# Kernel tuning notes

Hardware: AMD Instinct MI355X
Metric: run time of the kernel (lower is better)

The kernel has to match this reference:

```python
"""Hybrid decoder block with parallel head groups (Hymba-style integration).

One layer, over all SEQ positions at once:
  h = x + 1/2 * SwiGLU_1(RMSNorm(h))                        (macaron half-step FFN, before mixing)
  u = RMSNorm(h); proj = u @ W_in                           (one combined input projection)
     columns -> [HGRN2 group: q | f | i | g] [short-conv group: B | C | v]
     HGRN2 group : 8 heads x 128, gated linear recurrence with state expansion, chunkwise, causal
     conv group  : y = B * conv_w3(C * v), depthwise causal width-3 convolution, 8 channel groups
  h = h + W_out(concat(groupnorm outputs))                  (one output projection)
  h = h + 1/2 * SwiGLU_2(RMSNorm(h))                        (macaron half-step FFN, after mixing)
  h = h + sigmoid(RMSNorm(h) @ W_pg) * (p[i] @ W_pe)        (per-layer input embedding)
  y = RMSNorm_final(h)
Inputs : x (BATCH, SEQ, D_MODEL), p (DEPTH, BATCH, SEQ, 256), parameters stacked over DEPTH.
Output : (BATCH, SEQ, D_MODEL).
"""
import jax, jax.numpy as jnp
from jax import lax

D_MODEL = 2048
BATCH = 4
SEQ = 2048
DEPTH = 1

PLE_DIM = 256
MIX_W = D_MODEL
HGRN_W = MIX_W // 2
CONV_W = MIX_W - HGRN_W
HGRN_HEAD_DIM = 128
HGRN_HEADS = HGRN_W // HGRN_HEAD_DIM
HGRN_CHUNK = 64
CONV_K = 3
CONV_GROUPS = 8
D_FF = 5632
EPS = 1e-6
MIX_IN = 4 * HGRN_W + 3 * CONV_W
SPLITS = [HGRN_W, 2 * HGRN_W, 3 * HGRN_W, 4 * HGRN_W,
          4 * HGRN_W + CONV_W, 4 * HGRN_W + 2 * CONV_W]


def rms_norm(x, g):
    xf = x.astype(jnp.float32)
    r = lax.rsqrt(jnp.mean(xf * xf, axis=-1, keepdims=True) + EPS)
    return (xf * r).astype(x.dtype) * g


def swiglu(x, w_gate, w_up, w_down):
    return (jax.nn.silu(x @ w_gate) * (x @ w_up)) @ w_down


def hgrn2_chunked(q, f_logit, v, lb):
    """HGRN2 recurrence. q, f_logit, v: (B, S, H, Dh); lb: (H, Dh) lower bound.
    f_t = lb + (1-lb) sigmoid(f_logit_t); k_t = 1 - f_t
    S_t = diag(f_t) S_{t-1} + k_t outer v_t ;  o_t = S_t^T silu(q_t)
    Chunkwise: intra-chunk masked pairwise decays, inter-chunk state carried by scan."""
    bsz, s, h, dh = q.shape
    nc = s // HGRN_CHUNK
    qf = jax.nn.silu(q.astype(jnp.float32))
    f = lb + (1.0 - lb) * jax.nn.sigmoid(f_logit.astype(jnp.float32))
    k = 1.0 - f
    log_f = jnp.log(f)
    vf = v.astype(jnp.float32)

    def to_chunks(a):
        return a.reshape(bsz, nc, HGRN_CHUNK, h, dh).transpose(1, 0, 3, 2, 4)

    qc, kc, vc, lc = to_chunks(qf), to_chunks(k), to_chunks(vf), to_chunks(log_f)
    bc = jnp.cumsum(lc, axis=-2)
    causal = jnp.tril(jnp.ones((HGRN_CHUNK, HGRN_CHUNK), dtype=bool))

    def step(state, xs):
        qx, kx, vx, bx = xs
        rel = bx[..., :, None, :] - bx[..., None, :, :]
        decay = jnp.exp(jnp.where(causal[:, :, None], rel, -jnp.inf))
        scores = jnp.einsum('bhtk,bhsk,bhtsk->bhts', qx, kx, decay)
        o = (jnp.einsum('bhts,bhsv->bhtv', scores, vx)
             + jnp.einsum('bhtk,bhkv->bhtv', qx * jnp.exp(bx), state))
        b_last = bx[..., -1:, :]
        state = (jnp.exp(b_last)[..., 0, :, None] * state
                 + jnp.einsum('bhsk,bhsv->bhkv', kx * jnp.exp(b_last - bx), vx))
        return state, o

    s0 = jnp.zeros((bsz, h, dh, dh), jnp.float32)
    _, o = lax.scan(step, s0, (qc, kc, vc, bc))
    return o.transpose(1, 0, 3, 2, 4).reshape(bsz, s, h, dh).astype(q.dtype)


def short_conv(b_gate, c_gate, v, w_conv):
    """y_t = B_t * sum_j w[j] * (C*v)_{t-2+j}, causal depthwise width-3. Inputs (B,S,Cw), w_conv (3,Cw)."""
    u = c_gate * v
    up = jnp.pad(u, ((0, 0), (CONV_K - 1, 0), (0, 0)))
    s = u.shape[1]
    y = w_conv[0] * up[:, 0:s] + w_conv[1] * up[:, 1:s + 1] + w_conv[2] * up[:, 2:s + 2]
    return b_gate * y


def setup_inputs(seed: int = 0) -> dict:
    key = jax.random.key(seed)
    ks = jax.random.split(key, 24)

    def w(k, shape, fan_in):
        return jax.random.normal(k, shape, jnp.float32) * (fan_in ** -0.5)

    def gain(k, shape):
        return 1.0 + 0.02 * jax.random.normal(k, shape, jnp.float32)

    return {
        "x": jax.random.normal(ks[0], (BATCH, SEQ, D_MODEL), jnp.float32),
        "p": jax.random.normal(ks[1], (DEPTH, BATCH, SEQ, PLE_DIM), jnp.float32),
        "norm_ffn1": gain(ks[2], (DEPTH, D_MODEL)),
        "ffn1_gate": w(ks[3], (DEPTH, D_MODEL, D_FF), D_MODEL),
        "ffn1_up": w(ks[4], (DEPTH, D_MODEL, D_FF), D_MODEL),
        "ffn1_down": w(ks[5], (DEPTH, D_FF, D_MODEL), D_FF),
        "norm_mix": gain(ks[6], (DEPTH, D_MODEL)),
        "w_in": w(ks[7], (DEPTH, D_MODEL, MIX_IN), D_MODEL),
        "conv_w": w(ks[8], (DEPTH, CONV_K, CONV_W), CONV_K),
        "hgrn_lb_logits": jax.random.normal(ks[9], (DEPTH + 1, HGRN_W), jnp.float32),
        "hgrn_norm": gain(ks[10], (DEPTH, HGRN_HEAD_DIM)),
        "conv_norm": gain(ks[11], (DEPTH, CONV_W)),
        "w_out": w(ks[12], (DEPTH, MIX_W, D_MODEL), MIX_W),
        "norm_ffn2": gain(ks[13], (DEPTH, D_MODEL)),
        "ffn2_gate": w(ks[14], (DEPTH, D_MODEL, D_FF), D_MODEL),
        "ffn2_up": w(ks[15], (DEPTH, D_MODEL, D_FF), D_MODEL),
        "ffn2_down": w(ks[16], (DEPTH, D_FF, D_MODEL), D_FF),
        "norm_ple": gain(ks[17], (DEPTH, D_MODEL)),
        "w_ple": w(ks[18], (DEPTH, PLE_DIM, D_MODEL), PLE_DIM),
        "w_ple_gate": w(ks[19], (DEPTH, D_MODEL, D_MODEL), D_MODEL),
        "norm_final": gain(ks[20], (D_MODEL,)),
    }


def reference(x, p, norm_ffn1, ffn1_gate, ffn1_up, ffn1_down, norm_mix, w_in, conv_w,
              hgrn_lb_logits, hgrn_norm, conv_norm, w_out, norm_ffn2, ffn2_gate, ffn2_up,
              ffn2_down, norm_ple, w_ple, w_ple_gate, norm_final):
    bsz, s, _ = x.shape
    lb_all = jnp.cumsum(jax.nn.softmax(hgrn_lb_logits.astype(jnp.float32), axis=0), axis=0)
    h = x
    for i in range(DEPTH):
        h = h + 0.5 * swiglu(rms_norm(h, norm_ffn1[i]), ffn1_gate[i], ffn1_up[i], ffn1_down[i])

        u = rms_norm(h, norm_mix[i])
        proj = u @ w_in[i]
        q, f_logit, v_h, g_h, b_c, c_c, v_c = jnp.split(proj, SPLITS, axis=-1)

        hd = (bsz, s, HGRN_HEADS, HGRN_HEAD_DIM)
        lb = lb_all[i].reshape(HGRN_HEADS, HGRN_HEAD_DIM)
        o_h = hgrn2_chunked(q.reshape(hd), f_logit.reshape(hd), v_h.reshape(hd), lb)
        o_h = rms_norm(o_h, hgrn_norm[i]) * jax.nn.silu(g_h.reshape(hd))
        o_h = o_h.reshape(bsz, s, HGRN_W)

        y_c = short_conv(b_c, c_c, v_c, conv_w[i])
        y_c = rms_norm(y_c.reshape(bsz, s, CONV_GROUPS, CONV_W // CONV_GROUPS),
                       conv_norm[i].reshape(CONV_GROUPS, CONV_W // CONV_GROUPS)).reshape(bsz, s, CONV_W)

        h = h + jnp.concatenate([o_h, y_c], axis=-1) @ w_out[i]

        h = h + 0.5 * swiglu(rms_norm(h, norm_ffn2[i]), ffn2_gate[i], ffn2_up[i], ffn2_down[i])

        gate = jax.nn.sigmoid(rms_norm(h, norm_ple[i]) @ w_ple_gate[i])
        h = h + gate * (p[i] @ w_ple[i])
    return rms_norm(h, norm_final)
```

## Files before the change

### kernel.hip

```cpp
#include <hip/hip_runtime.h>
#include <hip/hip_cooperative_groups.h>
#include <cstdio>
#include <cstdint>
namespace pg8 {
#define PG8_LAS __attribute__((address_space(3)))
typedef unsigned short bf16_t;
typedef short bf16x8 __attribute__((ext_vector_type(8)));
typedef float f32x4 __attribute__((ext_vector_type(4)));
typedef unsigned u32x4 __attribute__((ext_vector_type(4)));
constexpr int BM = 256, BK = 64, HALF = 128, HTB = HALF * BK * 2  , STAGE_BYTES = 8 * HTB, NXCD = 8, WGM = 8;

__host__ __device__ __forceinline__ int lds_byte(int r, int c) { const int st = (r >> 4) * 2 + (c >> 5), rr = r & 15, cc = c & 31, ob = rr * 64 + cc * 2; return st * 1024 + (ob ^ (((ob >> 9) & 1) << 5)); }
__host__ __device__ __forceinline__ void stage_rc(int b, int& R, int& C) { const int st = b / 1024, sb = b % 1024, swz = sb ^ (((sb >> 9) & 1) << 5); R = (st >> 1) * 16 + swz / 64; C = (st & 1) * 32 + (swz % 64) / 2; }
__host__ __device__ __forceinline__ int perm32(int rho) { const int n = rho >> 4, i = rho & 15; return 8 * (i >> 2) + 4 * n + (i & 3); }

struct Unit { int pm, pn; };
struct Gemm { const bf16_t* A; const bf16_t* Bt; int M, N, K; };

struct StaticOrder {
    int nM, nN, nwg, G, c;
    __host__ __device__ void init(int M, int N, int G_, int c_) { nM = M / BM; nN = N / BM; nwg = nM * nN; G = G_; c = c_; }
    __host__ __device__ bool next(int i, Unit& u) const {
        const long L = (long)i * G + c; if (L >= nwg) return false;
        int wgid = (int)L; { const int q = nwg / NXCD, r = nwg % NXCD, xcd = wgid % NXCD, off = wgid / NXCD; wgid = (xcd < r ? xcd * (q + 1) : r * (q + 1) + (xcd - r) * q) + off; }
// ... 185 lines not shown
                const int r = row0 + ai * 128 + m * 16; float sq = 0.f;
#pragma unroll
                for (int bj = 0; bj < 2; ++bj) {
                    const size_t off = (size_t)r * DM + col0 + bj * 128;
                    f32x4 v0 = *(const f32x4*)(R + off) + acc[ai][bj][m][0] * scale, v1 = *(const f32x4*)(R + off + 4) + acc[ai][bj][m][1] * scale;
                    *(f32x4*)(H + off) = v0; *(f32x4*)(H + off + 4) = v1;
                    u32x4 w; w.x = cvt_pk_bf16(v0[0], v0[1]); w.y = cvt_pk_bf16(v0[2], v0[3]); w.z = cvt_pk_bf16(v1[0], v1[1]); w.w = cvt_pk_bf16(v1[2], v1[3]);
                    *(u32x4*)(XB + off) = w;
                    sq += (v0[0] * v0[0] + v0[1] * v0[1]) + (v0[2] * v0[2] + v0[3] * v0[3]) + (v1[0] * v1[0] + v1[1] * v1[1]) + (v1[2] * v1[2] + v1[3] * v1[3]);
                }
                sq += __shfl_xor(sq, 16); sq += __shfl_xor(sq, 32);
                if (fq == 0) atomicAdd(ss_out + r, sq);
            }
    }
};
struct EpiMixIn {
    static constexpr bool PERM = true, AFTER_DRAIN = false;
    const float* ss; const float* lbl;
    bf16_t *QS, *UC; float* LF;
    __device__ __forceinline__ void operator()(const f32x4 (&acc)[2][2][4][2], const Unit& u, int wr, int wc, int fr, int fq) const {
        const int row0 = u.pm * 256 + wr * 64 + fr; const int sec = u.pn >> 2;
        if (u.pn >= 20) {
            const int col0 = (u.pn - 20) * 128 + wc * 32 + 8 * fq;
#pragma unroll
            for (int ai = 0; ai < 2; ++ai)
#pragma unroll
                for (int m = 0; m < 4; ++m) {
                    const int r = row0 + ai * 128 + m * 16; const float ri = rinv_of(ss[r]); const float ri2 = ri * ri;
                    float v[8];
#pragma unroll
                    for (int n = 0; n < 2; ++n)
#pragma unroll
                        for (int j = 0; j < 4; ++j) v[n * 4 + j] = acc[ai][0][m][n][j] * acc[ai][1][m][n][j] * ri2;
                    u32x4 w; w.x = cvt_pk_bf16(v[0], v[1]); w.y = cvt_pk_bf16(v[2], v[3]); w.z = cvt_pk_bf16(v[4], v[5]); w.w = cvt_pk_bf16(v[6], v[7]);
                    *(u32x4*)(UC + (size_t)r * CW + col0) = w;
                }
            return;
        }
        const int col0 = (u.pn & 3) * 256 + wc * 32 + 8 * fq;
        if (sec == 1) {
#pragma unroll
            for (int bj = 0; bj < 2; ++bj)
#pragma unroll
                for (int n = 0; n < 2; ++n) {
                    const int c = col0 + bj * 128 + 4 * n; const f32x4 l0 = *(const f32x4*)(lbl + c), l1 = *(const f32x4*)(lbl + 1024 + c);
                    f32x4 lb; lb[0] = fsigmoid(l0[0] - l1[0]); lb[1] = fsigmoid(l0[1] - l1[1]); lb[2] = fsigmoid(l0[2] - l1[2]); lb[3] = fsigmoid(l0[3] - l1[3]);
#pragma unroll
                    for (int ai = 0; ai < 2; ++ai)
#pragma unroll
                        for (int m = 0; m < 4; ++m) {
                            const int r = row0 + ai * 128 + m * 16; const float ri = rinv_of(ss[r]);
                            const f32x4 x = acc[ai][bj][m][n]; f32x4 o;
                            o[0] = __logf(lb[0] + (1.0f - lb[0]) * fsigmoid(x[0] * ri)); o[1] = __logf(lb[1] + (1.0f - lb[1]) * fsigmoid(x[1] * ri));
                            o[2] = __logf(lb[2] + (1.0f - lb[2]) * fsigmoid(x[2] * ri)); o[3] = __logf(lb[3] + (1.0f - lb[3]) * fsigmoid(x[3] * ri));
                            *(f32x4*)(LF + (size_t)r * HW + c) = o;
                        }
                }
            return;
        }
        bf16_t* dst = QS + (size_t)(sec == 0 ? 0 : sec - 1) * ((size_t)M_TOK * HW);
        const bool act = (sec == 0 || sec == 3);
#pragma unroll
        for (int ai = 0; ai < 2; ++ai)
#pragma unroll
            for (int m = 0; m < 4; ++m) {
                const int r = row0 + ai * 128 + m * 16; const float ri = rinv_of(ss[r]);
#pragma unroll
                for (int bj = 0; bj < 2; ++bj) {
                    float v[8];
#pragma unroll
                    for (int n = 0; n < 2; ++n)
#pragma unroll
                        for (int j = 0; j < 4; ++j) { const float x = acc[ai][bj][m][n][j] * ri; v[n * 4 + j] = act ? fsilu(x) : x; }
                    u32x4 w; w.x = cvt_pk_bf16(v[0], v[1]); w.y = cvt_pk_bf16(v[2], v[3]); w.z = cvt_pk_bf16(v[4], v[5]); w.w = cvt_pk_bf16(v[6], v[7]);
                    *(u32x4*)(dst + (size_t)r * HW + col0 + bj * 128) = w;
                }
            }
    }
};
struct EpiStoreBf16 {
    static constexpr bool PERM = true, AFTER_DRAIN = false;
    bf16_t* O;
    __device__ __forceinline__ void operator()(const f32x4 (&acc)[2][2][4][2], const Unit& u, int wr, int wc, int fr, int fq) const {
        const int row0 = u.pm * 256 + wr * 64 + fr, col0 = u.pn * 256 + wc * 32 + 8 * fq;
#pragma unroll
        for (int ai = 0; ai < 2; ++ai)
#pragma unroll
            for (int m = 0; m < 4; ++m) {
                const int r = row0 + ai * 128 + m * 16;
#pragma unroll
                for (int bj = 0; bj < 2; ++bj) {
                    const f32x4 v0 = acc[ai][bj][m][0], v1 = acc[ai][bj][m][1];
                    u32x4 w; w.x = cvt_pk_bf16(v0[0], v0[1]); w.y = cvt_pk_bf16(v0[2], v0[3]); w.z = cvt_pk_bf16(v1[0], v1[1]); w.w = cvt_pk_bf16(v1[2], v1[3]);
                    *(u32x4*)(O + (size_t)r * DM + col0 + bj * 128) = w;
                }
            }
    }
};
struct EpiPleGate {
    static constexpr bool PERM = true, AFTER_DRAIN = false;
    float* H; const bf16_t* P; const float* ss;
    __device__ __forceinline__ void operator()(const f32x4 (&acc)[2][2][4][2], const Unit& u, int wr, int wc, int fr, int fq) const {
        const int row0 = u.pm * 256 + wr * 64 + fr, col0 = u.pn * 256 + wc * 32 + 8 * fq;
#pragma unroll
        for (int ai = 0; ai < 2; ++ai)
#pragma unroll
            for (int m = 0; m < 4; ++m) {
                const int r = row0 + ai * 128 + m * 16; const float ri = rinv_of(ss[r]);
#pragma unroll
                for (int bj = 0; bj < 2; ++bj) {
                    const size_t off = (size_t)r * DM + col0 + bj * 128;
                    const u32x4 pw = *(const u32x4*)(P + off);
                    f32x4 v0 = *(const f32x4*)(H + off), v1 = *(const f32x4*)(H + off + 4);
                    const f32x4 a0 = acc[ai][bj][m][0], a1 = acc[ai][bj][m][1];
                    v0[0] += fsigmoid(a0[0] * ri) * bflo(pw.x); v0[1] += fsigmoid(a0[1] * ri) * bfhi(pw.x);
                    v0[2] += fsigmoid(a0[2] * ri) * bflo(pw.y); v0[3] += fsigmoid(a0[3] * ri) * bfhi(pw.y);
                    v1[0] += fsigmoid(a1[0] * ri) * bflo(pw.z); v1[1] += fsigmoid(a1[1] * ri) * bfhi(pw.z);
                    v1[2] += fsigmoid(a1[2] * ri) * bflo(pw.w); v1[3] += fsigmoid(a1[3] * ri) * bfhi(pw.w);
                    *(f32x4*)(H + off) = v0; *(f32x4*)(H + off + 4) = v1;
                }
            }
    }
};

template <int MODE>
__device__ __forceinline__ void p0_item(const float* W, const float* W2, const float* gain, int K, int N, bf16_t* WT, LAS float* scr, int item, int lane) {
    const int nblk_k = K / 64; const int nb = item / nblk_k, kb = item % nblk_k; const int k0 = 64 * kb, n0 = 32 * nb;
    const float* src = W; int c0 = n0;
    if (MODE == 1) { const int t = n0 >> 8, bj = (n0 >> 7) & 1, c = n0 & 127; src = bj ? W2 : W; c0 = 128 * t + c; }
    if (MODE == 2) { if (n0 >= 5120) { const int tt = n0 - 5120; const int t = tt >> 8, bj = (tt >> 7) & 1, c = tt & 127; c0 = 5120 + 1024 * bj + 128 * t + c; } }
    float v[32], gg[32];
    const float* sp = src + (size_t)(k0 + (lane >> 5)) * N + c0 + (lane & 31);
#pragma unroll
    for (int i = 0; i < 32; ++i) v[i] = sp[(size_t)(2 * i) * N];
    if (gain) {
#pragma unroll
        for (int i = 0; i < 32; ++i) gg[i] = gain[k0 + 2 * i + (lane >> 5)];
#pragma unroll
        for (int i = 0; i < 32; ++i) v[i] *= gg[i];
    }
#pragma unroll
    for (int i = 0; i < 32; ++i) scr[(2 * i + (lane >> 5)) * 33 + (lane & 31)] = v[i];
    asm volatile("s_waitcnt lgkmcnt(0)" ::: "memory");
    const int c = lane & 7;
#pragma unroll
    for (int j = 0; j < 4; ++j) { const int n = (lane >> 3) + 8 * j; const LAS float* s = scr + (8 * c) * 33 + n;
        u32x4 o; o.x = cvt_pk_bf16(s[0 * 33], s[1 * 33]); o.y = cvt_pk_bf16(s[2 * 33], s[3 * 33]); o.z = cvt_pk_bf16(s[4 * 33], s[5 * 33]); o.w = cvt_pk_bf16(s[6 * 33], s[7 * 33]);
        *(u32x4*)(WT + (size_t)(n0 + n) * K + k0 + 8 * c) = o; }
    asm volatile("s_waitcnt lgkmcnt(0)" ::: "memory");
}

struct Args { const float* in[21]; float* out; unsigned char* ws; int ph_lo, ph_hi; };

__device__ __forceinline__ void phase0(const Args& a, LAS unsigned char* lds, int wave, int lane) {
    unsigned char* ws = a.ws;
    LAS float* scr = (LAS float*)(lds + wave * 16384);
    const int gw = blockIdx.x * 8 + wave, NGW = gridDim.x * 8;
    constexpr int I0 = 32 * 352, I1 = 88 * 64, I2 = 32 * 224, I3 = 32 * 64, I7 = 4 * 64;
    constexpr int NIT = 2 * I0 + 2 * I1 + I2 + 2 * I3 + I7;
    for (int it = gw; it < NIT; it += NGW) {
        int r = it;
        if (r < I0) { p0_item<1>(a.in[3], a.in[4], a.in[2], DM, FF, (bf16_t*)(ws + WS_W1GU), scr, r, lane); continue; } r -= I0;
        if (r < I0) { p0_item<1>(a.in[14], a.in[15], a.in[13], DM, FF, (bf16_t*)(ws + WS_W2GU), scr, r, lane); continue; } r -= I0;
        if (r < I1) { p0_item<0>(a.in[5], nullptr, nullptr, FF, DM, (bf16_t*)(ws + WS_W1D), scr, r, lane); continue; } r -= I1;
        if (r < I1) { p0_item<0>(a.in[16], nullptr, nullptr, FF, DM, (bf16_t*)(ws + WS_W2D), scr, r, lane); continue; } r -= I1;
        if (r < I2) { p0_item<2>(a.in[7], nullptr, a.in[6], DM, MIXIN, (bf16_t*)(ws + WS_WIN), scr, r, lane); continue; } r -= I2;
        if (r < I3) { p0_item<0>(a.in[12], nullptr, nullptr, DM, DM, (bf16_t*)(ws + WS_WOUT), scr, r, lane); continue; } r -= I3;
        if (r < I3) { p0_item<0>(a.in[19], nullptr, a.in[17], DM, DM, (bf16_t*)(ws + WS_WPG), scr, r, lane); continue; } r -= I3;
        p0_item<0>(a.in[18], nullptr, nullptr, PLE, DM, (bf16_t*)(ws + WS_WPE), scr, r, lane);
    }
    float* SS = (float*)(ws + WS_SS);
    for (int m = gw; m < M_TOK; m += NGW) {
        const f32x4* xr = (const f32x4*)(a.in[0] + (size_t)m * DM) + lane; u32x2* xb = (u32x2*)((bf16_t*)(ws + WS_XB) + (size_t)m * DM) + lane;
        float s = 0.f;
#pragma unroll
        for (int j = 0; j < 8; ++j) { const f32x4 v = xr[64 * j]; s += (v[0] * v[0] + v[1] * v[1]) + (v[2] * v[2] + v[3] * v[3]);
            u32x2 w; w.x = cvt_pk_bf16(v[0], v[1]); w.y = cvt_pk_bf16(v[2], v[3]); xb[64 * j] = w; }
        s = wave_sum(s);
        if (lane == 0) { SS[m] = s; SS[8192 + m] = 0.f; SS[16384 + m] = 0.f; SS[24576 + m] = 0.f; }
    }
    { const int gt = blockIdx.x * 512 + threadIdx.x, NT = gridDim.x * 512;
      for (int i = gt; i < M_TOK * PLE / 4; i += NT) { const f32x4 v = ((const f32x4*)a.in[1])[i]; u32x2 w; w.x = cvt_pk_bf16(v[0], v[1]); w.y = cvt_pk_bf16(v[2], v[3]); ((u32x2*)(ws + WS_PB))[i] = w; } }
}

constexpr int HP = 136, VP = 72;
constexpr int L_QT = 0, L_QH = L_QT + 64 * HP * 2, L_KA = L_QH + 64 * HP * 2, L_KB = L_KA + 64 * HP * 2, L_ST = L_KB + 32 * HP * 2, L_VT = L_ST + 128 * HP * 2,
              L_P = L_VT + 128 * VP * 2, L_SEG = L_P + 64 * VP * 2, L_PART = L_SEG + 4 * 128 * 4, L_RINV = L_PART + 8 * 64 * 4, L_HEND = L_RINV + 256, L_KT = 0;
static_assert(L_HEND <= LDS_BYTES, "LDS");
#define MFMA16(a, b, c) __builtin_amdgcn_mfma_f32_16x16x32_bf16((a), (b), (c), 0, 0, 0)
__device__ __forceinline__ bf16_t f2bf(float x) { return (bf16_t)(cvt_pk_bf16(x, 0.f) & 0xffffu); }

__device__ __forceinline__ void hgrn_pass_a(const Args& a, LAS unsigned char* lds, int wave, int lane) {
    unsigned char* ws = a.ws;
    const float* LF = (const float*)(ws + WS_LF); const bf16_t* VH = (const bf16_t*)(ws + WS_VH); float* U = (float*)(ws + WS_U); float* Dd = (float*)(ws + WS_DD);
    const int tid = threadIdx.x, k = tid & 127, sg = tid >> 7, fr = lane & 15, fq = lane >> 4;
    LAS bf16_t* VT = (LAS bf16_t*)(lds + L_VT); LAS bf16_t* KT = (LAS bf16_t*)(lds + L_KT); LAS float* SEG = (LAS float*)(lds + L_SEG);
    for (int item = blockIdx.x; item < 1024; item += gridDim.x) {
        const int row0 = (item >> 3) * 64, cb = (item & 7) * 128;
        float lf[16], b[16];
#pragma unroll
        for (int i = 0; i < 16; ++i) lf[i] = LF[(size_t)(row0 + 16 * sg + i) * HW + cb + k];
        u32x4 vv[2];
#pragma unroll
        for (int j = 0; j < 2; ++j) { const int idx = tid + 512 * j; vv[j] = *(const u32x4*)(VH + (size_t)(row0 + (idx >> 4)) * HW + cb + 8 * (idx & 15)); }
        float run = 0.f;
#pragma unroll
        for (int i = 0; i < 16; ++i) { run += lf[i]; b[i] = run; }
        SEG[sg * 128 + k] = run;
        __syncthreads();
        const float s0 = SEG[k], s1 = SEG[128 + k], s2 = SEG[256 + k], s3 = SEG[384 + k];
        const float pre = sg == 0 ? 0.f : (sg == 1 ? s0 : (sg == 2 ? s0 + s1 : s0 + s1 + s2));
        const float blast = s0 + s1 + s2 + s3;
        unsigned pk[8];
#pragma unroll
        for (int i = 0; i < 8; ++i) {
            const float e0 = (1.0f - __expf(lf[2 * i])) * __expf(blast - (pre + b[2 * i])), e1 = (1.0f - __expf(lf[2 * i + 1])) * __expf(blast - (pre + b[2 * i + 1]));
            pk[i] = cvt_pk_bf16(e0, e1); }
        { u32x4 w0, w1; w0.x = pk[0]; w0.y = pk[1]; w0.z = pk[2]; w0.w = pk[3]; w1.x = pk[4]; w1.y = pk[5]; w1.z = pk[6]; w1.w = pk[7];
          *(LAS u32x4*)(KT + k * VP + 16 * sg) = w0; *(LAS u32x4*)(KT + k * VP + 16 * sg + 8) = w1; }
#pragma unroll
        for (int j = 0; j < 2; ++j) { const int idx = tid + 512 * j, s = idx >> 4, v0 = 8 * (idx & 15);
            VT[(v0 + 0) * VP + s] = (bf16_t)(vv[j].x & 0xffffu); VT[(v0 + 1) * VP + s] = (bf16_t)(vv[j].x >> 16);
            VT[(v0 + 2) * VP + s] = (bf16_t)(vv[j].y & 0xffffu); VT[(v0 + 3) * VP + s] = (bf16_t)(vv[j].y >> 16);
            VT[(v0 + 4) * VP + s] = (bf16_t)(vv[j].z & 0xffffu); VT[(v0 + 5) * VP + s] = (bf16_t)(vv[j].z >> 16);
            VT[(v0 + 6) * VP + s] = (bf16_t)(vv[j].w & 0xffffu); VT[(v0 + 7) * VP + s] = (bf16_t)(vv[j].w >> 16); }
        if (sg == 0) Dd[item * 128 + k] = __expf(blast);
        __syncthreads();
        const bf16x8 a0 = *(const LAS bf16x8*)(VT + (16 * wave + fr) * VP + fq * 8), a1 = *(const LAS bf16x8*)(VT + (16 * wave + fr) * VP + 32 + fq * 8);
        float* up = U + (size_t)item * 16384 + (16 * wave + 4 * fq) * 128 + fr;
#pragma unroll
        for (int kt = 0; kt < 8; ++kt) {
            const bf16x8 b0 = *(const LAS bf16x8*)(KT + (16 * kt + fr) * VP + fq * 8), b1 = *(const LAS bf16x8*)(KT + (16 * kt + fr) * VP + 32 + fq * 8);
            f32x4 acc = {0.f, 0.f, 0.f, 0.f};
            acc = MFMA16(a0, b0, acc); acc = MFMA16(a1, b1, acc);
            up[16 * kt] = acc[0]; up[16 * kt + 128] = acc[1]; up[16 * kt + 256] = acc[2]; up[16 * kt + 384] = acc[3];
        }
        __syncthreads();
    }
}

__device__ __forceinline__ void hgrn_scan(const Args& a) {
    unsigned char* ws = a.ws;
    const float* U = (const float*)(ws + WS_U); const float* Dd = (const float*)(ws + WS_DD); bf16_t* SP = (bf16_t*)(ws + WS_S);
    for (int e = (blockIdx.x * 512 + threadIdx.x) * 4; e < 32 * 16384; e += gridDim.x * 512 * 4) {
        const int bh = e >> 14, vk = e & 16383, bb = bh >> 3, h = bh & 7;
        f32x4 S = {0.f, 0.f, 0.f, 0.f};
#pragma unroll 8
        for (int ci = 0; ci < 32; ++ci) {
            const size_t item = (size_t)((bb * 32 + ci) * 8 + h);
            const f32x4 u = *(const f32x4*)(U + item * 16384 + vk); const f32x4 d = *(const f32x4*)(Dd + item * 128 + (vk & 127));
            u32x2 w; w.x = cvt_pk_bf16(S[0], S[1]); w.y = cvt_pk_bf16(S[2], S[3]); *(u32x2*)(SP + item * 16384 + vk) = w;
            S = d * S + u;
        }
    }
}

__device__ __forceinline__ void conv_mixer(const Args& a, int wave, int lane) {
    unsigned char* ws = a.ws;
    const bf16_t* BC = (const bf16_t*)(ws + WS_BC); const bf16_t* UC = (const bf16_t*)(ws + WS_UC); bf16_t* MIX = (bf16_t*)(ws + WS_MIX);
    const float* cn = a.in[11]; const float* cw = a.in[8];
    const int gw = blockIdx.x * 8 + wave, NGW = gridDim.x * 8;
    for (int it = gw; it < M_TOK * 2; it += NGW) {
        const int row = it >> 1, c = (it & 1) * 512 + lane * 8, t = row & (SEQ - 1);
        const size_t off = (size_t)row * CW + c;
        const u32x4 z = {0u, 0u, 0u, 0u};
        const u32x4 u0 = *(const u32x4*)(UC + off), u1 = t >= 1 ? *(const u32x4*)(UC + off - CW) : z, u2 = t >= 2 ? *(const u32x4*)(UC + off - 2 * CW) : z, bg = *(const u32x4*)(BC + off);
        float y[8]; float ssq = 0.f;
#pragma unroll
        for (int q = 0; q < 4; ++q) {
            const unsigned a0 = u0[q], a1 = u1[q], a2 = u2[q], bb = bg[q]; const int cc = c + 2 * q;
            y[2 * q] = bflo(bb) * (cw[cc] * bflo(a2) + cw[CW + cc] * bflo(a1) + cw[2 * CW + cc] * bflo(a0));
            y[2 * q + 1] = bfhi(bb) * (cw[cc + 1] * bfhi(a2) + cw[CW + cc + 1] * bfhi(a1) + cw[2 * CW + cc + 1] * bfhi(a0));
            ssq += y[2 * q] * y[2 * q] + y[2 * q + 1] * y[2 * q + 1];
        }
        ssq += __shfl_xor(ssq, 1); ssq += __shfl_xor(ssq, 2); ssq += __shfl_xor(ssq, 4); ssq += __shfl_xor(ssq, 8);
        const float ri = rsqrtf(ssq * (1.0f / 128) + EPS);
        u32x4 w;
        w.x = cvt_pk_bf16(y[0] * ri * cn[c], y[1] * ri * cn[c + 1]); w.y = cvt_pk_bf16(y[2] * ri * cn[c + 2], y[3] * ri * cn[c + 3]);
        w.z = cvt_pk_bf16(y[4] * ri * cn[c + 4], y[5] * ri * cn[c + 5]); w.w = cvt_pk_bf16(y[6] * ri * cn[c + 6], y[7] * ri * cn[c + 7]);
        *(u32x4*)(MIX + (size_t)row * DM + HW + c) = w;
    }
}

__device__ __forceinline__ void hgrn_pass_c(const Args& a, LAS unsigned char* lds, int wave, int lane) {
    unsigned char* ws = a.ws;
    const float* LF = (const float*)(ws + WS_LF); const bf16_t* VH = (const bf16_t*)(ws + WS_VH); const bf16_t* QS = (const bf16_t*)(ws + WS_QS); const bf16_t* GH = (const bf16_t*)(ws + WS_GH);
    const bf16_t* SP = (const bf16_t*)(ws + WS_S); bf16_t* MIX = (bf16_t*)(ws + WS_MIX); const float* hn = a.in[10];
    const int tid = threadIdx.x, k = tid & 127, sg = tid >> 7, fr = lane & 15, fq = lane >> 4;
    LAS bf16_t* QT = (LAS bf16_t*)(lds + L_QT); LAS bf16_t* QH = (LAS bf16_t*)(lds + L_QH); LAS bf16_t* KA = (LAS bf16_t*)(lds + L_KA); LAS bf16_t* KB = (LAS bf16_t*)(lds + L_KB);
    LAS bf16_t* ST = (LAS bf16_t*)(lds + L_ST); LAS bf16_t* VT = (LAS bf16_t*)(lds + L_VT); LAS bf16_t* P = (LAS bf16_t*)(lds + L_P);
    LAS float* SEG = (LAS float*)(lds + L_SEG); LAS float* PART = (LAS float*)(lds + L_PART); LAS float* RINV = (LAS float*)(lds + L_RINV);
    for (int item = blockIdx.x; item < 1024; item += gridDim.x) {
        const int row0 = (item >> 3) * 64, cb = (item & 7) * 128;
        float lf[16], b[16]; bf16_t qh[16];
#pragma unroll
        for (int i = 0; i < 16; ++i) { lf[i] = LF[(size_t)(row0 + 16 * sg + i) * HW + cb + k]; qh[i] = QS[(size_t)(row0 + 16 * sg + i) * HW + cb + k]; }
        u32x4 vv[2], sv[4];
#pragma unroll
        for (int j = 0; j < 2; ++j) { const int idx = tid + 512 * j; vv[j] = *(const u32x4*)(VH + (size_t)(row0 + (idx >> 4)) * HW + cb + 8 * (idx & 15)); }
#pragma unroll
        for (int j = 0; j < 4; ++j) { const int idx = tid + 512 * j; sv[j] = *(const u32x4*)(SP + (size_t)item * 16384 + (idx >> 4) * 128 + 8 * (idx & 15)); }
        float run = 0.f;
#pragma unroll
        for (int i = 0; i < 16; ++i) { run += lf[i]; b[i] = run; }
        SEG[sg * 128 + k] = run;
        __syncthreads();
        const float s0 = SEG[k], s1 = SEG[128 + k], s2 = SEG[256 + k];
        const float pre = sg == 0 ? 0.f : (sg == 1 ? s0 : (sg == 2 ? s0 + s1 : s0 + s1 + s2));
        const float beta1 = s0 + s1, beta = sg >= 2 ? beta1 : 0.f;
#pragma unroll
        for (int i = 0; i < 16; ++i) {
            const int s = 16 * sg + i; const float bi = pre + b[i], kk = 1.0f - __expf(lf[i]), qv = bf2f(qh[i]);
            QT[s * HP + k] = f2bf(qv * __expf(bi - beta)); QH[s * HP + k] = f2bf(qv * __expf(bi));
            KA[s * HP + k] = f2bf(kk * __expf(fminf(beta - bi, 80.f)));
            if (sg < 2) KB[s * HP + k] = f2bf(kk * __expf(beta1 - bi));
        }
#pragma unroll
        for (int j = 0; j < 2; ++j) { const int idx = tid + 512 * j, s = idx >> 4, v0 = 8 * (idx & 15);
            VT[(v0 + 0) * VP + s] = (bf16_t)(vv[j].x & 0xffffu); VT[(v0 + 1) * VP + s] = (bf16_t)(vv[j].x >> 16);
            VT[(v0 + 2) * VP + s] = (bf16_t)(vv[j].y & 0xffffu); VT[(v0 + 3) * VP + s] = (bf16_t)(vv[j].y >> 16);
            VT[(v0 + 4) * VP + s] = (bf16_t)(vv[j].z & 0xffffu); VT[(v0 + 5) * VP + s] = (bf16_t)(vv[j].z >> 16);
            VT[(v0 + 6) * VP + s] = (bf16_t)(vv[j].w & 0xffffu); VT[(v0 + 7) * VP + s] = (bf16_t)(vv[j].w >> 16); }
#pragma unroll
        for (int j = 0; j < 4; ++j) { const int idx = tid + 512 * j; *(LAS u32x4*)(ST + (idx >> 4) * HP + 8 * (idx & 15)) = sv[j]; }
        __syncthreads();
#pragma unroll
        for (int pp = 0; pp < 2; ++pp) {
            const int p = wave + 8 * pp, tt = p >> 2, st = p & 3;
            f32x4 acc = {0.f, 0.f, 0.f, 0.f};
            if (st <= tt) {
                const LAS bf16_t* kb = (tt >= 2 && st < 2) ? KB : KA;
#pragma unroll
                for (int ks = 0; ks < 4; ++ks) { const bf16x8 af = *(const LAS bf16x8*)(QT + (16 * tt + fr) * HP + ks * 32 + fq * 8), bfr = *(const LAS bf16x8*)(kb + (16 * st + fr) * HP + ks * 32 + fq * 8);
                    acc = MFMA16(af, bfr, acc); }
            }
#pragma unroll
            for (int r = 0; r < 4; ++r) { const bool keep = (st < tt) || (st == tt && fr <= 4 * fq + r); P[(16 * tt + 4 * fq + r) * VP + 16 * st + fr] = f2bf(keep ? acc[r] : 0.f); }
        }
        __syncthreads();
        bf16x8 bs[4], bv[2];
#pragma unroll
        for (int ks = 0; ks < 4; ++ks) bs[ks] = *(const LAS bf16x8*)(ST + (16 * wave + fr) * HP + ks * 32 + fq * 8);
#pragma unroll
        for (int ks = 0; ks < 2; ++ks) bv[ks] = *(const LAS bf16x8*)(VT + (16 * wave + fr) * VP + ks * 32 + fq * 8);
        f32x4 o[4];
#pragma unroll
        for (int tt = 0; tt < 4; ++tt) {
            f32x4 acc = {0.f, 0.f, 0.f, 0.f};
#pragma unroll
            for (int ks = 0; ks < 4; ++ks) { const bf16x8 af = *(const LAS bf16x8*)(QH + (16 * tt + fr) * HP + ks * 32 + fq * 8); acc = MFMA16(af, bs[ks], acc); }
            { const bf16x8 af = *(const LAS bf16x8*)(P + (16 * tt + fr) * VP + fq * 8); acc = MFMA16(af, bv[0], acc); }
            if (tt >= 2) { const bf16x8 af = *(const LAS bf16x8*)(P + (16 * tt + fr) * VP + 32 + fq * 8); acc = MFMA16(af, bv[1], acc); }
            o[tt] = acc;
        }
#pragma unroll
        for (int tt = 0; tt < 4; ++tt)
#pragma unroll
            for (int r = 0; r < 4; ++r) { float x = o[tt][r] * o[tt][r]; x += __shfl_xor(x, 1); x += __shfl_xor(x, 2); x += __shfl_xor(x, 4); x += __shfl_xor(x, 8);
                if (fr == 0) PART[wave * 64 + 16 * tt + 4 * fq + r] = x; }
        __syncthreads();
        if (tid < 64) { float s = 0.f;
#pragma unroll
            for (int w = 0; w < 8; ++w) s += PART[w * 64 + tid];
            RINV[tid] = rsqrtf(s * (1.0f / 128) + EPS); }
        __syncthreads();
        const float hnv = hn[16 * wave + fr];
#pragma unroll
        for (int tt = 0; tt < 4; ++tt)
#pragma unroll
            for (int r = 0; r < 4; ++r) { const int t = 16 * tt + 4 * fq + r; const size_t row = (size_t)(row0 + t);
                const float g = bf2f(GH[row * HW + cb + 16 * wave + fr]);
                MIX[row * DM + cb + 16 * wave + fr] = f2bf(o[tt][r] * RINV[t] * hnv * g); }
        __syncthreads();
    }
}

__device__ __forceinline__ void phase_final(const Args& a, int wave, int lane) {
    const int gw = blockIdx.x * 8 + wave, NGW = gridDim.x * 8; const float* gF = a.in[20];
    for (int m = gw; m < M_TOK; m += NGW) {
        f32x4* xr = (f32x4*)(a.out + (size_t)m * DM) + lane; f32x4 v[8]; float s = 0.f;
#pragma unroll
        for (int j = 0; j < 8; ++j) { v[j] = xr[64 * j]; s += (v[j][0] * v[j][0] + v[j][1] * v[j][1]) + (v[j][2] * v[j][2] + v[j][3] * v[j][3]); }
        const float ri = rinv_of(wave_sum(s));
#pragma unroll
        for (int j = 0; j < 8; ++j) { const f32x4 g = ((const f32x4*)gF)[64 * j + lane]; xr[64 * j] = v[j] * ri * g; }
    }
}

#define XB_TMO      128
#define XB_XCNT(j)  (256  + 64 * (j))
#define XB_XSUB(j)  (1280 + 64 * (j))
#define XB_XGEN(j)  (2304 + 64 * (j))
#define XB_TOP      3328
#define XB_TOPGEN   3392
#define XCD_BAR_WORDS 3456
#define XB_SPIN_CAP (1u << 18)

__device__ __forceinline__ unsigned xb_ld(unsigned* p)              { return __hip_atomic_load(p, __ATOMIC_RELAXED, __HIP_MEMORY_SCOPE_AGENT); }
__device__ __forceinline__ unsigned xb_add(unsigned* p, unsigned v) { return __hip_atomic_fetch_add(p, v, __ATOMIC_RELAXED, __HIP_MEMORY_SCOPE_AGENT); }
__device__ __forceinline__ unsigned xb_xcc_id() { return (unsigned)__builtin_amdgcn_s_getreg((3 << 11) | 20) & 0xFu; }
#define XB_SPIN(cond, bar) do { unsigned _sp = 0; while (cond) { __builtin_amdgcn_s_sleep(1); \
    if ((++_sp & 255u) == 0u) { if (xb_ld(&(bar)[XB_TMO])) break; if (_sp > XB_SPIN_CAP) { atomicAdd(&(bar)[XB_TMO], 1u); break; } } } } while (0)

struct XcdBarrier {
    unsigned* bar; unsigned x;
    volatile LAS unsigned* st;
};

__device__ __forceinline__ XcdBarrier xcd_barrier_post(unsigned* bar, volatile LAS unsigned* st) {
    XcdBarrier b; b.bar = bar; b.x = xb_xcc_id(); b.st = st;
    if (threadIdx.x == 0) (void)xb_add(&bar[XB_XCNT(b.x)], 1u);
    return b;
}
__device__ __forceinline__ void xcd_barrier_complete(unsigned* bar, unsigned x, unsigned& nloc, unsigned& nx) {
    const unsigned G = gridDim.x * gridDim.y * gridDim.z;
    unsigned sum, cnt, mine, sp = 0u;
    for (;;) {
        sum = 0u; cnt = 0u; mine = 0u;
#pragma unroll
        for (unsigned j = 0; j < 16; ++j) { const unsigned c = xb_ld(&bar[XB_XCNT(j)]); sum += c; cnt += (c > 0u) ? 1u : 0u; mine = (j == x) ? c : mine; }
        if (sum == G) break;
        __builtin_amdgcn_s_sleep(1);
        if ((++sp & 255u) == 0u) { if (xb_ld(&bar[XB_TMO])) break; if (sp > XB_SPIN_CAP) { atomicAdd(&bar[XB_TMO], 1u); break; } }
    }
    nloc = mine > 0u ? mine : 1u; nx = cnt > 0u ? cnt : 1u;
}

__device__ __forceinline__ void xcd_barrier(const XcdBarrier& b) {
    asm volatile("s_waitcnt vmcnt(0)" ::: "memory");
    __syncthreads();
    if (threadIdx.x == 0) {
        unsigned* bar = b.bar;
        __builtin_amdgcn_s_waitcnt(0);
        unsigned nloc = b.st[0], nx = b.st[1];
        if (nloc == 0u) { xcd_barrier_complete(bar, b.x, nloc, nx); b.st[0] = nloc; b.st[1] = nx; }
        const unsigned old = xb_add(&bar[XB_XSUB(b.x)], 1u);
        const unsigned gen = old / nloc;
        if (old + 1u == (gen + 1u) * nloc) {
            __builtin_amdgcn_fence(__ATOMIC_RELEASE, "agent");
            asm volatile("s_waitcnt vmcnt(0)" ::: "memory");
            const unsigned og = xb_add(&bar[XB_TOP], 1u);
            const unsigned tg = og / nx;
            if (og + 1u == (tg + 1u) * nx) xb_add(&bar[XB_TOPGEN], 1u);
            else XB_SPIN(xb_ld(&bar[XB_TOPGEN]) == tg, bar);
            __builtin_amdgcn_fence(__ATOMIC_ACQUIRE, "agent");
            xb_add(&bar[XB_XGEN(b.x)], 1u);
            asm volatile("s_waitcnt vmcnt(0)" ::: "memory");
        } else {
            XB_SPIN(xb_ld(&bar[XB_XGEN(b.x)]) == gen, bar);
            __builtin_amdgcn_fence(__ATOMIC_ACQUIRE, "agent");
            asm volatile("s_waitcnt vmcnt(0)" ::: "memory");
        }
    }
    __syncthreads();
}


template <class Epi>
__device__ __forceinline__ void run_gemm(LAS unsigned char* lds, const bf16_t* A, const bf16_t* Bt, int N, int K, const Epi& E) {
    pg8::Gemm g; g.A = A; g.Bt = Bt; g.M = M_TOK; g.N = N; g.K = K;
    pg8::StaticOrder S; S.init(M_TOK, N, (int)gridDim.x, (int)blockIdx.x);
    pg8::gemm_phase<Epi, pg8::StaticOrder, true, true>(lds, g, S, E);
}

__global__ void __launch_bounds__(512, 2) fwd_kernel(Args a) {
    extern __shared__ __attribute__((aligned(16))) unsigned char lds_raw[];
    LAS unsigned char* lds = (LAS unsigned char*)lds_raw;
    cg::grid_group grid = cg::this_grid();
    volatile LAS unsigned* xst = (volatile LAS unsigned*)(lds + LDS_BYTES - 16);
    if (threadIdx.x < 4) xst[threadIdx.x] = 0u;
    __syncthreads();
    XcdBarrier xbar = xcd_barrier_post((unsigned*)(a.ws + WS_BAR), xst);
    const int tid = threadIdx.x, lane = tid & 63, wave = __builtin_amdgcn_readfirstlane(tid >> 6);
    unsigned char* ws = a.ws;
    float* SS = (float*)(ws + WS_SS);
    bf16_t* XB = (bf16_t*)(ws + WS_XB); bf16_t* G = (bf16_t*)(ws + WS_G); bf16_t* MIX = (bf16_t*)(ws + WS_MIX);
#define PH(i) if (a.ph_lo <= (i) && (i) < a.ph_hi)
#define SYNC(i) if (a.ph_lo <= (i) && (i) + 1 < a.ph_hi) { if ((i) == 0) grid.sync(); else xcd_barrier(xbar); }
    PH(0) { phase0(a, lds, wave, lane); } SYNC(0)
    PH(1) { EpiGateUp E; E.G = G; E.ss = SS; run_gemm(lds, XB, (const bf16_t*)(ws + WS_W1GU), 2 * FF, DM, E); } SYNC(1)
    PH(2) { EpiResid E; E.R = a.in[0]; E.H = a.out; E.XB = XB; E.ss_out = SS + 8192; E.scale = 0.5f; run_gemm(lds, G, (const bf16_t*)(ws + WS_W1D), DM, FF, E); } SYNC(2)
    PH(3) { EpiMixIn E; E.ss = SS + 8192; E.lbl = a.in[9]; E.QS = (bf16_t*)(ws + WS_QS);
            E.UC = (bf16_t*)(ws + WS_UC); E.LF = (float*)(ws + WS_LF); run_gemm(lds, XB, (const bf16_t*)(ws + WS_WIN), MIXIN, DM, E); } SYNC(3)
    PH(4) { hgrn_pass_a(a, lds, wave, lane); } SYNC(4)
    PH(5) { hgrn_scan(a); conv_mixer(a, wave, lane); } SYNC(5)
    PH(6) { hgrn_pass_c(a, lds, wave, lane); } SYNC(6)
    PH(7) { EpiResid E; E.R = a.out; E.H = a.out; E.XB = XB; E.ss_out = SS + 16384; E.scale = 1.0f; run_gemm(lds, MIX, (const bf16_t*)(ws + WS_WOUT), DM, DM, E); } SYNC(7)
    PH(8) { EpiGateUp E; E.G = G; E.ss = SS + 16384; run_gemm(lds, XB, (const bf16_t*)(ws + WS_W2GU), 2 * FF, DM, E); } SYNC(8)
    PH(9) { EpiResid E; E.R = a.out; E.H = a.out; E.XB = XB; E.ss_out = SS + 24576; E.scale = 0.5f; run_gemm(lds, G, (const bf16_t*)(ws + WS_W2D), DM, FF, E); } SYNC(9)
    PH(10) { { EpiStoreBf16 E; E.O = (bf16_t*)(ws + WS_PLE); int kp = PLE; asm volatile("" : "+s"(kp)); run_gemm(lds, (const bf16_t*)(ws + WS_PB), (const bf16_t*)(ws + WS_WPE), DM, kp, E); }
             { EpiPleGate E; E.H = a.out; E.P = (const bf16_t*)(ws + WS_PLE); E.ss = SS + 24576; run_gemm(lds, XB, (const bf16_t*)(ws + WS_WPG), DM, DM, E); } } SYNC(10)
    PH(11) { phase_final(a, wave, lane); }
#undef PH
#undef SYNC
}

#ifndef MK_MULTI
#define MK_MULTI 0
#endif
extern "C" void kernel_launch(void* const* d_in, const int* in_sizes, int n_in, void* d_out, int out_size, void* d_ws, size_t ws_size, hipStream_t stream) {
    static int grid = 0;
    if (grid == 0) {
        if (n_in != 21 || out_size != M_TOK * DM || ws_size < WS_END) { fprintf(stderr, "kernel_launch: unexpected shapes (n_in %d out %d ws %zu need %zu)\n", n_in, out_size, ws_size, (size_t)WS_END); grid = -1; return; }
        int dev = 0, cus = 0, per_cu = 0;
        hipGetDevice(&dev); hipDeviceGetAttribute(&cus, hipDeviceAttributeMultiprocessorCount, dev);
        if (hipFuncSetAttribute((const void*)fwd_kernel, hipFuncAttributeMaxDynamicSharedMemorySize, LDS_BYTES) != hipSuccess) { fprintf(stderr, "kernel_launch: hipFuncSetAttribute failed\n"); grid = -1; return; }
        if (hipOccupancyMaxActiveBlocksPerMultiprocessor(&per_cu, (const void*)fwd_kernel, 512, LDS_BYTES) != hipSuccess || per_cu < 1) { fprintf(stderr, "kernel_launch: occupancy query failed (%d)\n", per_cu); grid = -1; return; }
        grid = cus * per_cu;
    }
    if (grid < 0) return;
    Args a{};
    for (int i = 0; i < 21; ++i) a.in[i] = (const float*)d_in[i];
    a.out = (float*)d_out; a.ws = (unsigned char*)d_ws;
#if MK_MULTI
    for (int p = 0; p < NPHASE; ++p) { a.ph_lo = p; a.ph_hi = p + 1; hipLaunchKernelGGL(fwd_kernel, dim3(grid), dim3(512), LDS_BYTES, stream, a); }
#else
    a.ph_lo = 0; a.ph_hi = NPHASE;
    if (hipMemsetAsync((char*)d_ws + WS_BAR, 0, XCD_BAR_WORDS * 4, stream) != hipSuccess) { fprintf(stderr, "kernel_launch: memset failed\n"); return; }
    void* args[] = {&a};
    hipError_t e = hipLaunchCooperativeKernel((void*)fwd_kernel, dim3(grid), dim3(512), args, LDS_BYTES, stream);
    if (e != hipSuccess) fprintf(stderr, "cooperative launch failed: %s (grid %d)\n", hipGetErrorString(e), grid);
#endif
}
```

Baseline: 1.698 ms.

## Defer late weight conversions into idle tail blocks of early GEMM phases

```diff
diff --git a/kernel.hip b/kernel.hip
--- a/kernel.hip
+++ b/kernel.hip
@@ -361,23 +361,34 @@
 
 struct Args { const float* in[21]; float* out; unsigned char* ws; int ph_lo, ph_hi; };
 
+constexpr int CV_I0 = 32 * 352, CV_I1 = 88 * 64, CV_I2 = 32 * 224, CV_I3 = 32 * 64, CV_I7 = 4 * 64;
+constexpr int CV_END = 2 * CV_I0 + 2 * CV_I1 + CV_I2 + 2 * CV_I3 + CV_I7, CV_T1 = CV_END - 10000, CV_T0 = CV_T1 - 10000;
+__device__ __forceinline__ void conv_range(const Args& a, LAS unsigned char* lds, int wave, int lane, int lo, int hi, int w0, int nw) {
+    unsigned char* ws = a.ws;
+    LAS float* scr = (LAS float*)(lds + wave * 16384);
+    for (int it = lo + w0; it < hi; it += nw) {
+        int r = it;
+        if (r < CV_I0) { p0_item<1>(a.in[3], a.in[4], a.in[2], DM, FF, (bf16_t*)(ws + WS_W1GU), scr, r, lane); continue; } r -= CV_I0;
+        if (r < CV_I2) { p0_item<2>(a.in[7], nullptr, a.in[6], DM, MIXIN, (bf16_t*)(ws + WS_WIN), scr, r, lane); continue; } r -= CV_I2;
+        if (r < CV_I3) { p0_item<0>(a.in[12], nullptr, nullptr, DM, DM, (bf16_t*)(ws + WS_WOUT), scr, r, lane); continue; } r -= CV_I3;
+        if (r < CV_I3) { p0_item<0>(a.in[19], nullptr, a.in[17], DM, DM, (bf16_t*)(ws + WS_WPG), scr, r, lane); continue; } r -= CV_I3;
+        if (r < CV_I7) { p0_item<0>(a.in[18], nullptr, nullptr, PLE, DM, (bf16_t*)(ws + WS_WPE), scr, r, lane); continue; } r -= CV_I7;
+        if (r < CV_I1) { p0_item<0>(a.in[16], nullptr, nullptr, FF, DM, (bf16_t*)(ws + WS_W2D), scr, r, lane); continue; } r -= CV_I1;
+        if (r < CV_I0) { p0_item<1>(a.in[14], a.in[15], a.in[13], DM, FF, (bf16_t*)(ws + WS_W2GU), scr, r, lane); continue; } r -= CV_I0;
+        p0_item<0>(a.in[5], nullptr, nullptr, FF, DM, (bf16_t*)(ws + WS_W1D), scr, r, lane);
+    }
+}
+__device__ __forceinline__ bool tail_block(int nunits) { const int r = nunits % (int)gridDim.x; return r != 0 && (int)blockIdx.x >= r; }
+__device__ __forceinline__ void conv_tail(const Args& a, LAS unsigned char* lds, int wave, int lane, int nunits, int lo, int hi) {
+    const int r = nunits % (int)gridDim.x;
+    if (r == 0) { conv_range(a, lds, wave, lane, lo, hi, blockIdx.x * 8 + wave, gridDim.x * 8); return; }
+    if ((int)blockIdx.x >= r) conv_range(a, lds, wave, lane, lo, hi, ((int)blockIdx.x - r) * 8 + wave, ((int)gridDim.x - r) * 8);
+}
+
 __device__ __forceinline__ void phase0(const Args& a, LAS unsigned char* lds, int wave, int lane) {
     unsigned char* ws = a.ws;
-    LAS float* scr = (LAS float*)(lds + wave * 16384);
     const int gw = blockIdx.x * 8 + wave, NGW = gridDim.x * 8;
-    constexpr int I0 = 32 * 352, I1 = 88 * 64, I2 = 32 * 224, I3 = 32 * 64, I7 = 4 * 64;
-    constexpr int NIT = 2 * I0 + 2 * I1 + I2 + 2 * I3 + I7;
-    for (int it = gw; it < NIT; it += NGW) {
-        int r = it;
-        if (r < I0) { p0_item<1>(a.in[3], a.in[4], a.in[2], DM, FF, (bf16_t*)(ws + WS_W1GU), scr, r, lane); continue; } r -= I0;
-        if (r < I0) { p0_item<1>(a.in[14], a.in[15], a.in[13], DM, FF, (bf16_t*)(ws + WS_W2GU), scr, r, lane); continue; } r -= I0;
-        if (r < I1) { p0_item<0>(a.in[5], nullptr, nullptr, FF, DM, (bf16_t*)(ws + WS_W1D), scr, r, lane); continue; } r -= I1;
-        if (r < I1) { p0_item<0>(a.in[16], nullptr, nullptr, FF, DM, (bf16_t*)(ws + WS_W2D), scr, r, lane); continue; } r -= I1;
-        if (r < I2) { p0_item<2>(a.in[7], nullptr, a.in[6], DM, MIXIN, (bf16_t*)(ws + WS_WIN), scr, r, lane); continue; } r -= I2;
-        if (r < I3) { p0_item<0>(a.in[12], nullptr, nullptr, DM, DM, (bf16_t*)(ws + WS_WOUT), scr, r, lane); continue; } r -= I3;
-        if (r < I3) { p0_item<0>(a.in[19], nullptr, a.in[17], DM, DM, (bf16_t*)(ws + WS_WPG), scr, r, lane); continue; } r -= I3;
-        p0_item<0>(a.in[18], nullptr, nullptr, PLE, DM, (bf16_t*)(ws + WS_WPE), scr, r, lane);
-    }
+    conv_range(a, lds, wave, lane, 0, CV_T0, gw, NGW);
     float* SS = (float*)(ws + WS_SS);
     for (int m = gw; m < M_TOK; m += NGW) {
         const f32x4* xr = (const f32x4*)(a.in[0] + (size_t)m * DM) + lane; u32x2* xb = (u32x2*)((bf16_t*)(ws + WS_XB) + (size_t)m * DM) + lane;
@@ -680,17 +691,18 @@
     if (threadIdx.x < 4) xst[threadIdx.x] = 0u;
     __syncthreads();
     XcdBarrier xbar = xcd_barrier_post((unsigned*)(a.ws + WS_BAR), xst);
+    if (a.ph_lo == 0 && a.ph_hi == NPHASE) grid.sync();
     const int tid = threadIdx.x, lane = tid & 63, wave = __builtin_amdgcn_readfirstlane(tid >> 6);
     unsigned char* ws = a.ws;
     float* SS = (float*)(ws + WS_SS);
     bf16_t* XB = (bf16_t*)(ws + WS_XB); bf16_t* G = (bf16_t*)(ws + WS_G); bf16_t* MIX = (bf16_t*)(ws + WS_MIX);
 #define PH(i) if (a.ph_lo <= (i) && (i) < a.ph_hi)
-#define SYNC(i) if (a.ph_lo <= (i) && (i) + 1 < a.ph_hi) { if ((i) == 0) grid.sync(); else xcd_barrier(xbar); }
+#define SYNC(i) if (a.ph_lo <= (i) && (i) + 1 < a.ph_hi) { xcd_barrier(xbar); }
     PH(0) { phase0(a, lds, wave, lane); } SYNC(0)
-    PH(1) { EpiGateUp E; E.G = G; E.ss = SS; run_gemm(lds, XB, (const bf16_t*)(ws + WS_W1GU), 2 * FF, DM, E); } SYNC(1)
+    PH(1) { EpiGateUp E; E.G = G; E.ss = SS; run_gemm(lds, XB, (const bf16_t*)(ws + WS_W1GU), 2 * FF, DM, E); conv_tail(a, lds, wave, lane, 32 * 44, CV_T1, CV_END); } SYNC(1)
     PH(2) { EpiResid E; E.R = a.in[0]; E.H = a.out; E.XB = XB; E.ss_out = SS + 8192; E.scale = 0.5f; run_gemm(lds, G, (const bf16_t*)(ws + WS_W1D), DM, FF, E); } SYNC(2)
     PH(3) { EpiMixIn E; E.ss = SS + 8192; E.lbl = a.in[9]; E.QS = (bf16_t*)(ws + WS_QS);
-            E.UC = (bf16_t*)(ws + WS_UC); E.LF = (float*)(ws + WS_LF); run_gemm(lds, XB, (const bf16_t*)(ws + WS_WIN), MIXIN, DM, E); } SYNC(3)
+            E.UC = (bf16_t*)(ws + WS_UC); E.LF = (float*)(ws + WS_LF); run_gemm(lds, XB, (const bf16_t*)(ws + WS_WIN), MIXIN, DM, E); conv_tail(a, lds, wave, lane, 32 * 28, CV_T0, CV_T1); } SYNC(3)
     PH(4) { hgrn_pass_a(a, lds, wave, lane); } SYNC(4)
     PH(5) { hgrn_scan(a); conv_mixer(a, wave, lane); } SYNC(5)
     PH(6) { hgrn_pass_c(a, lds, wave, lane); } SYNC(6)
```

After: 1.663 ms. 1.02x faster.
